# Kernel optimization log

Measured on AMD Instinct MI355X. Metric: run time of the kernel, lower is better.

## Reference

```python
import jax, jax.numpy as jnp
from jax import lax

D_MODEL = 1024
BATCH = 32
SEQ = 256
DEPTH = 2
DEC_BATCH = 2
DEC_SEQ = 2048
PAST_LEN = 512

GRID_W = 64
HEAD_DIM = 64
GROUP_WIDTH = D_MODEL // 4
CONV_CH = GROUP_WIDTH
MLA_HEADS = GROUP_WIDTH // HEAD_DIM
MLA_NOPE = 64
MLA_ROPE = 32
MLA_V = GROUP_WIDTH // MLA_HEADS
MLA_Q_LORA = 192
MLA_KV_LORA = 128
GQA_HEADS = GROUP_WIDTH // HEAD_DIM
GQA_KV_HEADS = 2
SWA_HEADS = GROUP_WIDTH // HEAD_DIM
SWA_KV_HEADS = 2
WINDOW = 128
Q_BLOCK = 128
D_FF = 2816
ROPE_THETA = 10000.0
EPS = 1e-6
NEG_INF = -1e30
ATTN_SCALE = HEAD_DIM ** -0.5
MLA_SCALE = (MLA_NOPE + MLA_ROPE) ** -0.5
IN_SIZES = (3 * CONV_CH, MLA_Q_LORA, MLA_KV_LORA, MLA_ROPE, GQA_HEADS * HEAD_DIM,
            2 * GQA_KV_HEADS * HEAD_DIM, SWA_HEADS * HEAD_DIM, 2 * SWA_KV_HEADS * HEAD_DIM)
IN_COLS = sum(IN_SIZES)
IN_SPLITS = tuple(sum(IN_SIZES[:i + 1]) for i in range(len(IN_SIZES) - 1))


def rmsnorm(x, g):
    xf = x.astype(jnp.float32)
    y = xf * lax.rsqrt(jnp.mean(xf * xf, axis=-1, keepdims=True) + EPS)
    return (y * g.astype(jnp.float32)).astype(x.dtype)


def conv3(x, w):
    xp = jnp.pad(x, ((0, 0), (1, 1), (0, 0)))
    return xp[:, :-2] * w[0] + xp[:, 1:-1] * w[1] + xp[:, 2:] * w[2]


def axial_tables(T, dim):
    rows = T // GRID_W
    row = jnp.repeat(jnp.arange(rows, dtype=jnp.float32), GRID_W)
    col = jnp.tile(jnp.arange(GRID_W, dtype=jnp.float32), rows)
    half = dim // 2
    inv = jnp.power(ROPE_THETA, -jnp.arange(0, half, 2, dtype=jnp.float32) / half)
    ar = row[:, None] * inv
    ac = col[:, None] * inv
    return (jnp.cos(ar)[:, None, :], jnp.sin(ar)[:, None, :], jnp.cos(ac)[:, None, :], jnp.sin(ac)[:, None, :])


def rope_half(x, c, s):
    x1, x2 = jnp.split(x, 2, axis=-1)
    return jnp.concatenate([x1 * c - x2 * s, x2 * c + x1 * s], axis=-1)


def axial_rope(x, tables):
    cr, sr, cc, sc = tables
    xr, xc = jnp.split(x.astype(jnp.float32), 2, axis=-1)
    return jnp.concatenate([rope_half(xr, cr, sr), rope_half(xc, cc, sc)], axis=-1).astype(x.dtype)


def group_heads(q, kvh):
    B, T, H, d = q.shape
    return q.reshape(B, T, kvh, H // kvh, d)


def blocked_attention(qs, ks, vs, scale, sink=None):
    B, T, KVH, G, _ = qs[0].shape
    nb = T // Q_BLOCK
    qb = tuple(jnp.moveaxis(q.reshape(B, nb, Q_BLOCK, *q.shape[2:]), 1, 0) for q in qs)
    sizes = [k.shape[1] for k in ks]

    def one(qblk):
        logits = [jnp.einsum('bqkgd,bskd->bkgqs', qi, ki).astype(jnp.float32) * scale for qi, ki in zip(qblk, ks)]
        if sink is not None:
            logits.append(jnp.broadcast_to(sink.reshape(KVH, G)[None, :, :, None, None].astype(jnp.float32),
                                           (B, KVH, G, Q_BLOCK, 1)))
        p = jax.nn.softmax(jnp.concatenate(logits, axis=-1), axis=-1)
        outs = []
        off = 0
        for vi, n in zip(vs, sizes):
            outs.append(jnp.einsum('bkgqs,bskd->bqkgd', p[..., off:off + n].astype(vi.dtype), vi))
            off += n
        return sum(outs[1:], outs[0])

    o = lax.map(one, qb)
    return jnp.moveaxis(o, 0, 1).reshape(B, T, -1)


def windowed_attention(q, k, v, q_ctx, k_ctx, v_ctx, sink, scale):
    B, T, KVH, G, Dh = q.shape
    nb = T // Q_BLOCK
    W3 = 3 * Q_BLOCK

    def band(a):
        ab = jnp.pad(a, ((0, 0), (Q_BLOCK, Q_BLOCK), (0, 0), (0, 0))).reshape(B, nb + 2, Q_BLOCK, KVH, a.shape[-1])
        return jnp.concatenate([ab[:, :-2], ab[:, 1:-1], ab[:, 2:]], axis=2)

    kw, vw = band(k), band(v)
    qb = q.reshape(B, nb, Q_BLOCK, KVH, G, Dh)
    qcb = q_ctx.reshape(B, nb, Q_BLOCK, KVH, G, Dh)
    qpos = jnp.arange(nb)[:, None, None] * Q_BLOCK + jnp.arange(Q_BLOCK)[None, :, None]
    kpos = jnp.arange(nb)[:, None, None] * Q_BLOCK - Q_BLOCK + jnp.arange(W3)[None, None, :]
    valid = (jnp.abs(kpos - qpos) <= WINDOW) & (kpos >= 0) & (kpos < T)
    s_loc = jnp.einsum('bnqkgd,bnskd->bnkgqs', qb, kw).astype(jnp.float32) * scale
    s_loc = jnp.where(valid[None, :, None, None], s_loc, NEG_INF)
    s_ctx = jnp.einsum('bnqkgd,bskd->bnkgqs', qcb, k_ctx).astype(jnp.float32) * scale
    s_sink = jnp.broadcast_to(sink.reshape(KVH, G)[None, None, :, :, None, None].astype(jnp.float32),
                              (B, nb, KVH, G, Q_BLOCK, 1))
    p = jax.nn.softmax(jnp.concatenate([s_loc, s_ctx, s_sink], axis=-1), axis=-1)
    L = k_ctx.shape[1]
    out = (jnp.einsum('bnkgqs,bnskd->bnqkgd', p[..., :W3].astype(vw.dtype), vw)
           + jnp.einsum('bnkgqs,bskd->bnqkgd', p[..., W3:W3 + L].astype(v_ctx.dtype), v_ctx))
    return out.reshape(B, T, KVH * G * Dh)


def mla_kv(ckv, kpe, w_kv_b):
    B, S, _ = ckv.shape
    kv = (ckv @ w_kv_b).reshape(B, S, MLA_HEADS, MLA_NOPE + MLA_V)
    k_nope, v = jnp.split(kv, [MLA_NOPE], axis=-1)
    k = jnp.concatenate([k_nope, jnp.broadcast_to(kpe, (B, S, MLA_HEADS, MLA_ROPE)).astype(k_nope.dtype)], axis=-1)
    return k, v


def layer(x, cond, lp, cache=None, ropes=None):
    B, T, _ = x.shape
    mod = (jax.nn.silu(cond) @ lp['w_ada'] + lp['b_ada'])[:, None, :]
    sh1, sc1, g1, sh2, sc2, g2 = jnp.split(mod, 6, axis=-1)
    h = rmsnorm(x, lp['norm1']) * (1 + sc1) + sh1
    proj = h @ lp['w_in']
    pa, pcq, pckv, pkpe, pq_c, pkv_c, pq_d, pkv_d = jnp.split(proj, IN_SPLITS, axis=-1)
    xa, gb, gc = jnp.split(pa, 3, axis=-1)
    y_a = gb * conv3(gc * xa, lp['conv_a'])
    cq = rmsnorm(pcq, lp['mla_q_norm'])
    q = (cq @ lp['mla_wq_b']).reshape(B, T, MLA_HEADS, MLA_NOPE + MLA_ROPE)
    q_nope, q_pe = jnp.split(q, [MLA_NOPE], axis=-1)
    ckv = rmsnorm(pckv, lp['mla_kv_norm'])
    kpe = pkpe[:, :, None, :]
    qc = rmsnorm(pq_c.reshape(B, T, GQA_HEADS, HEAD_DIM), lp['gqa_q_norm'])
    kc, vc = jnp.split(pkv_c.reshape(B, T, 2 * GQA_KV_HEADS, HEAD_DIM), 2, axis=2)
    kc = rmsnorm(kc, lp['gqa_k_norm'])
    qd = pq_d.reshape(B, T, SWA_HEADS, HEAD_DIM)
    kd, vd = jnp.split(pkv_d.reshape(B, T, 2 * SWA_KV_HEADS, HEAD_DIM), 2, axis=2)
    q_mla_raw = jnp.concatenate([q_nope, q_pe], axis=-1)[:, :, :, None, :]
    if cache is None:
        k_m, v_m = mla_kv(ckv, kpe, lp['mla_wkv_b'])
        y_b = blocked_attention((q_mla_raw,), (k_m,), (v_m,), MLA_SCALE)
        y_c = blocked_attention((group_heads(qc, GQA_KV_HEADS),), (kc,), (vc,), ATTN_SCALE)
        y_d = blocked_attention((group_heads(qd, SWA_KV_HEADS),), (kd,), (vd,), ATTN_SCALE, lp['swa_sink'])
        new = (ckv, pkpe, kc, vc, kd, vd)
    else:
        ckv_x, kpe_x, kc_x, vc_x, kd_x, vd_x = cache
        rope64, rope32 = ropes
        q_mla_rot = jnp.concatenate([q_nope, axial_rope(q_pe, rope32)], axis=-1)[:, :, :, None, :]
        k_l, v_l = mla_kv(ckv, axial_rope(kpe, rope32), lp['mla_wkv_b'])
        k_x, v_x = mla_kv(ckv_x, kpe_x[:, :, None, :], lp['mla_wkv_b'])
        y_b = blocked_attention((q_mla_rot, q_mla_raw), (k_l, k_x), (v_l, v_x), MLA_SCALE)
        y_c = blocked_attention((group_heads(axial_rope(qc, rope64), GQA_KV_HEADS), group_heads(qc, GQA_KV_HEADS)),
                                (axial_rope(kc, rope64), kc_x), (vc, vc_x), ATTN_SCALE)
        y_d = windowed_attention(group_heads(axial_rope(qd, rope64), SWA_KV_HEADS), axial_rope(kd, rope64), vd,
                                 group_heads(qd, SWA_KV_HEADS), kd_x, vd_x, lp['swa_sink'], ATTN_SCALE)
        new = None
    y = jnp.concatenate([y_a, y_b, y_c, y_d], axis=-1) @ lp['w_out']
    x = x + g1 * y
    h = rmsnorm(x, lp['norm2']) * (1 + sc2) + sh2
    u = conv3(h @ lp['w_up'], lp['conv_ff'])
    ua, ub = jnp.split(u, 2, axis=-1)
    x = x + g2 * ((jax.nn.silu(ua) * ub) @ lp['w_down'])
    return x, new


def setup_inputs(seed: int = 0) -> dict:
    key = jax.random.key(seed)
    ks = iter(jax.random.split(key, 32))
    nrm = lambda shape, s: jax.random.normal(next(ks), shape, jnp.float32) * s
    gain = lambda shape: 1.0 + nrm(shape, 0.05)
    L = DEPTH
    return {
        'x_prompt': nrm((BATCH, SEQ, D_MODEL), 1.0),
        'x_sample': nrm((DEC_BATCH, DEC_SEQ, D_MODEL), 1.0),
        'cache_mla_ckv': nrm((DEC_BATCH, L, PAST_LEN, MLA_KV_LORA), 1.0),
        'cache_mla_kpe': nrm((DEC_BATCH, L, PAST_LEN, MLA_ROPE), 1.0),
        'cache_gqa_k': nrm((DEC_BATCH, L, PAST_LEN, GQA_KV_HEADS, HEAD_DIM), 1.0),
        'cache_gqa_v': nrm((DEC_BATCH, L, PAST_LEN, GQA_KV_HEADS, HEAD_DIM), 1.0),
        'cache_swa_k': nrm((DEC_BATCH, L, PAST_LEN, SWA_KV_HEADS, HEAD_DIM), 1.0),
        'cache_swa_v': nrm((DEC_BATCH, L, PAST_LEN, SWA_KV_HEADS, HEAD_DIM), 1.0),
        'c': nrm((DEC_BATCH, D_MODEL), 1.0),
        'c_ctx': nrm((D_MODEL,), 1.0),
        'w_ada': nrm((L, D_MODEL, 6 * D_MODEL), D_MODEL ** -0.5),
        'b_ada': nrm((L, 6 * D_MODEL), 0.01),
        'norm1': gain((L, D_MODEL)),
        'w_in': nrm((L, D_MODEL, IN_COLS), D_MODEL ** -0.5),
        'conv_a': nrm((L, 3, CONV_CH), 0.5),
        'mla_q_norm': gain((L, MLA_Q_LORA)),
        'mla_wq_b': nrm((L, MLA_Q_LORA, MLA_HEADS * (MLA_NOPE + MLA_ROPE)), MLA_Q_LORA ** -0.5),
        'mla_kv_norm': gain((L, MLA_KV_LORA)),
        'mla_wkv_b': nrm((L, MLA_KV_LORA, MLA_HEADS * (MLA_NOPE + MLA_V)), MLA_KV_LORA ** -0.5),
        'gqa_q_norm': gain((L, HEAD_DIM)),
        'gqa_k_norm': gain((L, HEAD_DIM)),
        'swa_sink': nrm((L, SWA_HEADS), 0.5),
        'w_out': nrm((L, D_MODEL, D_MODEL), D_MODEL ** -0.5),
        'norm2': gain((L, D_MODEL)),
        'w_up': nrm((L, D_MODEL, 2 * D_FF), D_MODEL ** -0.5),
        'conv_ff': nrm((L, 3, 2 * D_FF), 0.5),
        'w_down': nrm((L, D_FF, D_MODEL), D_FF ** -0.5),
        'final_norm': gain((D_MODEL,)),
    }


def reference(x_prompt, x_sample, cache_mla_ckv, cache_mla_kpe, cache_gqa_k, cache_gqa_v, cache_swa_k, cache_swa_v,
              c, c_ctx, w_ada, b_ada, norm1, w_in, conv_a, mla_q_norm, mla_wq_b, mla_kv_norm, mla_wkv_b,
              gqa_q_norm, gqa_k_norm, swa_sink, w_out, norm2, w_up, conv_ff, w_down, final_norm):
    T_lat = x_sample.shape[1]
    ropes = (axial_tables(T_lat, HEAD_DIM), axial_tables(T_lat, MLA_ROPE))
    xp, xs = x_prompt, x_sample
    states = []
    for l in range(DEPTH):
# ... rest of the reference not shown
```

## Files before the change

### kernel.hip

```cpp
#include <hip/hip_runtime.h>
#include <hip/hip_cooperative_groups.h>
#include <cstdio>
#include <cstdint>
namespace cg = cooperative_groups;

namespace pg8 {
#define PG8_LAS __attribute__((address_space(3)))
typedef unsigned short bf16_t;
typedef short bf16x8 __attribute__((ext_vector_type(8)));
typedef float f32x4 __attribute__((ext_vector_type(4)));
typedef unsigned u32x4 __attribute__((ext_vector_type(4)));
constexpr int BM = 256, BK = 64, HALF = 128, HTB = HALF * BK * 2, STAGE_BYTES = 8 * HTB, NXCD = 8, WGM = 8;

__host__ __device__ __forceinline__ int lds_byte(int r, int c) { const int st = (r >> 4) * 2 + (c >> 5), rr = r & 15, cc = c & 31, ob = rr * 64 + cc * 2; return st * 1024 + (ob ^ (((ob >> 9) & 1) << 5)); }
__host__ __device__ __forceinline__ void stage_rc(int b, int& R, int& C) { const int st = b / 1024, sb = b % 1024, swz = sb ^ (((sb >> 9) & 1) << 5); R = (st >> 1) * 16 + swz / 64; C = (st & 1) * 32 + (swz % 64) / 2; }
__host__ __device__ __forceinline__ int perm32(int rho) { const int n = rho >> 4, i = rho & 15; return 8 * (i >> 2) + 4 * n + (i & 3); }

struct Unit { int pm, pn; };
struct Gemm { const bf16_t* A; const bf16_t* Bt; int M, N, K; size_t bstep, bhalf; };

struct StaticOrder {
    int nM, nN, nwg, G, c;
    __host__ __device__ __forceinline__ void init(int M, int N, int G_, int c_) { nM = M / BM; nN = N / BM; nwg = nM * nN; G = G_; c = c_; }
    __host__ __device__ __forceinline__ bool next(int i, Unit& u) const {
// ... 27 lines not shown
__device__ __forceinline__ float shx_(float v, int m, int lane) { return __builtin_bit_cast(float, __builtin_amdgcn_ds_bpermute((lane ^ m) << 2, __builtin_bit_cast(int, v))); }
__device__ __forceinline__ void row_scales(const float* SS, int row0, int fr, int fq, float (&rs)[8]) {
    f32x4 t[8];
#pragma unroll
    for (int q = 0; q < 8; ++q) t[q] = *(const f32x4*)(SS + (size_t)(row0 + (q >> 2) * HALF + (q & 3) * 16) * 16 + 4 * fq);
    const int lane = fq * 16 + fr;
#pragma unroll
    for (int q = 0; q < 8; ++q) { float v = (t[q][0] + t[q][1]) + (t[q][2] + t[q][3]); v += shx_(v, 16, lane); v += shx_(v, 32, lane); rs[q] = __builtin_amdgcn_rsqf(v * (1.f / 1024.f) + 1e-6f); }
}
struct EpiBf16RS {
    static constexpr bool PERM = true, AFTER_DRAIN = false;
    bf16_t* O; int ldc; const float* SS; const float* bias; int ldb;
    __device__ __forceinline__ void operator()(const f32x4 (&acc)[2][2][4][2], const Unit& u, int wr, int wc, int fr, int fq) const {
        asm volatile("" : "+v"(fr), "+v"(fq));
        const int cnd = u.pm < 32 ? 0 : 1 + ((u.pm - 32) >> 3);
        const int row0 = u.pm * BM + wr * 64 + fr; const int col0 = u.pn * BM + wc * 32 + 8 * fq;
        const float* bp = bias + (size_t)cnd * ldb + col0;
        f32x4 bv[2][2];
#pragma unroll
        for (int bj = 0; bj < 2; ++bj)
#pragma unroll
            for (int n = 0; n < 2; ++n) bv[bj][n] = *(const f32x4*)(bp + bj * HALF + 4 * n);
        float rsv[8]; row_scales(SS, row0, fr, fq, rsv);
#pragma unroll
        for (int ai = 0; ai < 2; ++ai)
#pragma unroll
            for (int m = 0; m < 4; ++m) { const int row = row0 + ai * HALF + m * 16; const float rs = rsv[ai * 4 + m];
                bf16_t* rowp = O + (size_t)row * ldc + col0;
#pragma unroll
                for (int bj = 0; bj < 2; ++bj) { const f32x4 v0 = acc[ai][bj][m][0] * rs + bv[bj][0], v1 = acc[ai][bj][m][1] * rs + bv[bj][1];
                    u32x4 w; w.x = cvt_pk_bf16(v0[0], v0[1]); w.y = cvt_pk_bf16(v0[2], v0[3]); w.z = cvt_pk_bf16(v1[0], v1[1]); w.w = cvt_pk_bf16(v1[2], v1[3]);
                    *(u32x4*)(rowp + bj * HALF) = w; } }
    }
};
struct EpiResid {
    static constexpr bool PERM = false, AFTER_DRAIN = false;
    const float* r0; const float* r1; float* out; const float* gate;
    bf16_t* XN; float* SS; const float* nrm; const float* sc;
    __device__ __forceinline__ void operator()(const f32x4 (&acc)[2][2][4][2], const Unit& u, int wr, int wc, int fr, int fq) const {
        asm volatile("" : "+v"(fr), "+v"(fq));
        const int cnd = u.pm < 32 ? 0 : 1 + ((u.pm - 32) >> 3);
        const float* gp = gate + cnd * 6144;
        const int col0 = u.pn * BM + wc * 32 + 4 * fq;
        const int rowb = u.pm * BM + wr * 64 + fr;
        const float* rs = (u.pm < 32 ? r0 + (size_t)rowb * 1024 : r1 + (size_t)(rowb - 8192) * 1024) + col0;
        float* op = out + (size_t)rowb * 1024 + col0;
        const bool prep = XN != nullptr;
        f32x4 gv[2][2], hv[2][2];
#pragma unroll
        for (int bj = 0; bj < 2; ++bj)
#pragma unroll
            for (int n = 0; n < 2; ++n) { gv[bj][n] = *(const f32x4*)(gp + col0 + bj * HALF + n * 16);
                hv[bj][n] = (f32x4){0.f, 0.f, 0.f, 0.f};
                if (prep) hv[bj][n] = *(const f32x4*)(nrm + col0 + bj * HALF + n * 16) * (1.f + *(const f32x4*)(sc + cnd * 6144 + col0 + bj * HALF + n * 16)); }
        f32x4 xc[2][2], xn[2][2];
#pragma unroll
        for (int bj = 0; bj < 2; ++bj)
#pragma unroll
            for (int n = 0; n < 2; ++n) xc[bj][n] = *(const f32x4*)(rs + bj * HALF + n * 16);
#pragma unroll
        for (int it = 0; it < 8; ++it) { const int ai = it >> 2, m = it & 3; const size_t ro = (size_t)(ai * HALF + m * 16) * 1024;
            if (it < 7) { const int ai2 = (it + 1) >> 2, m2 = (it + 1) & 3; const size_t ro2 = (size_t)(ai2 * HALF + m2 * 16) * 1024;
#pragma unroll
                for (int bj = 0; bj < 2; ++bj)
#pragma unroll
                    for (int n = 0; n < 2; ++n) xn[bj][n] = *(const f32x4*)(rs + ro2 + bj * HALF + n * 16); }
            float ssq = 0.f;
#pragma unroll
            for (int bj = 0; bj < 2; ++bj)
#pragma unroll
                for (int n = 0; n < 2; ++n) { const f32x4 v = xc[bj][n] + gv[bj][n] * acc[ai][bj][m][n];
                    *(f32x4*)(op + ro + bj * HALF + n * 16) = v;
                    if (prep) { ssq += (v[0] * v[0] + v[1] * v[1]) + (v[2] * v[2] + v[3] * v[3]); const f32x4 h = v * hv[bj][n];
                        unsigned w0 = cvt_pk_bf16(h[0], h[1]), w1 = cvt_pk_bf16(h[2], h[3]);
                        typedef unsigned u32x2_ __attribute__((ext_vector_type(2)));
                        *(u32x2_*)(XN + (size_t)(rowb + ai * HALF + m * 16) * 1024 + col0 + bj * HALF + n * 16) = (u32x2_){w0, w1}; } }
            if (prep) { const int lane = fq * 16 + fr; ssq += shx_(ssq, 16, lane); ssq += shx_(ssq, 32, lane);
                if (fq == 0) SS[(size_t)(rowb + ai * HALF + m * 16) * 16 + u.pn * 4 + wc] = ssq; }
#pragma unroll
            for (int bj = 0; bj < 2; ++bj)
#pragma unroll
                for (int n = 0; n < 2; ++n) xc[bj][n] = xn[bj][n];
        }
    }
};

__device__ __forceinline__ float dpp_ror1(float v) { return __builtin_bit_cast(float, __builtin_amdgcn_mov_dpp(__builtin_bit_cast(int, v), 0x121, 0xf, 0xf, false)); }
__device__ __forceinline__ float dpp_ror15(float v) { return __builtin_bit_cast(float, __builtin_amdgcn_mov_dpp(__builtin_bit_cast(int, v), 0x12f, 0xf, 0xf, false)); }
struct EpiUpGate {
    static constexpr bool PERM = true, AFTER_DRAIN = false;
    bf16_t* ACT; const float* SS; const float* bias; int ldb; const float* cw; float* HALO; PG8_LAS unsigned char* xb;
    __device__ __forceinline__ void operator()(f32x4 (&acc)[2][2][4][2], const Unit& u, int wr, int wc, int fr, int fq) const {
        asm volatile("" : "+v"(fr), "+v"(fq));
        const int cnd = u.pm < 32 ? 0 : 1 + ((u.pm - 32) >> 3);
        const bool samp = u.pm >= 32;
        const int j0 = u.pn * HALF + wc * 32 + 8 * fq;
        const int row0 = u.pm * BM + wr * 64 + fr;
        { const float* bp = bias + (size_t)cnd * ldb + j0;
          f32x4 bv[2][2];
#pragma unroll
          for (int bj = 0; bj < 2; ++bj)
#pragma unroll
              for (int n = 0; n < 2; ++n) bv[bj][n] = *(const f32x4*)(bp + bj * 2816 + 4 * n);
          float rsv[8]; row_scales(SS, row0, fr, fq, rsv);
#pragma unroll
          for (int ai = 0; ai < 2; ++ai)
#pragma unroll
              for (int m = 0; m < 4; ++m) { const float rs = rsv[ai * 4 + m];
#pragma unroll
                  for (int bj = 0; bj < 2; ++bj)
#pragma unroll
                      for (int n = 0; n < 2; ++n) acc[ai][bj][m][n] = acc[ai][bj][m][n] * rs + bv[bj][n]; } }
        PG8_LAS f32x4* WL = (PG8_LAS f32x4*)(xb + 8192);
        if (fr == 0) {
            f32x4 wt[2][2][3];
#pragma unroll
            for (int n = 0; n < 2; ++n)
#pragma unroll
                for (int bj = 0; bj < 2; ++bj)
#pragma unroll
                    for (int k = 0; k < 3; ++k) wt[n][bj][k] = *(const f32x4*)(cw + k * 5632 + bj * 2816 + j0 + 4 * n);
#pragma unroll
            for (int n = 0; n < 2; ++n)
#pragma unroll
                for (int bj = 0; bj < 2; ++bj)
#pragma unroll
                    for (int k = 0; k < 3; ++k) WL[((((wr * 4 + wc) * 4 + fq) * 2 + n) * 2 + bj) * 3 + k] = wt[n][bj][k];
        }
        PG8_LAS f32x4* XB = (PG8_LAS f32x4*)xb;
        const int wv = wr * 4 + wc, pw = (wr ^ 1) * 4 + wc;
        if (fr == 0) {
#pragma unroll
            for (int ai = 0; ai < 2; ++ai)
#pragma unroll
                for (int bj = 0; bj < 2; ++bj)
#pragma unroll
                    for (int n = 0; n < 2; ++n) XB[((wv * 4 + ai * 2) * 2 + bj) * 8 + 2 * fq + n] = acc[ai][bj][0][n]; }
        if (fr == 15) {
#pragma unroll
            for (int ai = 0; ai < 2; ++ai)
#pragma unroll
                for (int bj = 0; bj < 2; ++bj)
#pragma unroll
                    for (int n = 0; n < 2; ++n) XB[((wv * 4 + ai * 2 + 1) * 2 + bj) * 8 + 2 * fq + n] = acc[ai][bj][3][n]; }
        asm volatile("s_waitcnt lgkmcnt(0)" ::: "memory"); __builtin_amdgcn_s_barrier(); asm volatile("" ::: "memory");
        float* hb = HALO + (size_t)(samp ? u.pm - 32 : 0) * 4 * 5632;
#pragma unroll
        for (int ai = 0; ai < 2; ++ai) {
            const bool has_ab = !(wr == 0 && ai == 0), has_bl = !(wr == 1 && ai == 1);
            const int wab = (wr == 0) ? 1 : (ai == 0 ? 1 : 3), wbl = (wr == 0) ? (ai == 0 ? 0 : 2) : 2;
            unsigned pk[4][4];
#pragma unroll
            for (int n = 0; n < 2; ++n) {
                f32x4 ca[4];
#pragma unroll
                for (int bj = 0; bj < 2; ++bj) {
                    const PG8_LAS f32x4* wlp = WL + ((((wr * 4 + wc) * 4 + fq) * 2 + n) * 2 + bj) * 3;
                    const f32x4 w0 = wlp[0], w1 = wlp[1], w2 = wlp[2];
                    f32x4 ab = (f32x4){0.f, 0.f, 0.f, 0.f}, bl = ab;
                    if (has_ab) ab = XB[((pw * 4 + wab) * 2 + bj) * 8 + 2 * fq + n];
                    if (has_bl) bl = XB[((pw * 4 + wbl) * 2 + bj) * 8 + 2 * fq + n];
#pragma unroll
                    for (int m = 0; m < 4; ++m) {
                        f32x4 cvm;
#pragma unroll
                        for (int i = 0; i < 4; ++i) {
// ... 184 lines not shown
    const int iv = __builtin_bit_cast(int, v);
    const float a = __builtin_bit_cast(float, __builtin_amdgcn_readlane(iv, 0)), b = __builtin_bit_cast(float, __builtin_amdgcn_readlane(iv, 16)),
                c = __builtin_bit_cast(float, __builtin_amdgcn_readlane(iv, 32)), d = __builtin_bit_cast(float, __builtin_amdgcn_readlane(iv, 48));
    return (a + b) + (c + d);
}
__device__ __forceinline__ float dot4(f32x4 a) { return (a[0] * a[0] + a[1] * a[1]) + (a[2] * a[2] + a[3] * a[3]); }
__device__ __forceinline__ f32x4 shfl4(f32x4 v, int m, int lane) { return (f32x4){shx(v[0], m, lane), shx(v[1], m, lane), shx(v[2], m, lane), shx(v[3], m, lane)}; }

__device__ __forceinline__ void transpose_item(const float* W, int N, bf16* WT, int ldk, int row_off, int k_off, float scale, LAS float* scr, int item, int lane) {
    const int nblk = (N + 63) / 64, kb = item / nblk, nb = item % nblk, k0 = 64 * kb, n0 = 64 * nb;
    const bool act = n0 + lane < N;
    const float* wp = W + (size_t)k0 * N + n0 + lane;
    float v[64];
#pragma unroll
    for (int i = 0; i < 64; ++i) v[i] = act ? wp[(size_t)i * N] : 0.f;
#pragma unroll
    for (int i = 0; i < 64; ++i) scr[i * 65 + lane] = v[i] * scale;
    asm volatile("s_waitcnt lgkmcnt(0)" ::: "memory");
    const int c = lane & 7;
#pragma unroll
    for (int j = 0; j < 8; ++j) { const int n = (lane >> 3) + 8 * j; const LAS float* s = scr + (8 * c) * 65 + n;
        u32x4 o; o.x = pk2(s[0 * 65], s[1 * 65]); o.y = pk2(s[2 * 65], s[3 * 65]); o.z = pk2(s[4 * 65], s[5 * 65]); o.w = pk2(s[6 * 65], s[7 * 65]);
        if (n0 + n < N) *(u32x4*)(WT + (size_t)(row_off + n0 + n) * ldk + k_off + k0 + 8 * c) = o; }
    asm volatile("s_waitcnt lgkmcnt(0)" ::: "memory");
}

template <class ArgsRef>
__device__ __forceinline__ void wconv(const ArgsRef& a, unsigned char* ws, int l, int sel, int w, int nwk, LAS float* scr, int lane) {
    constexpr int I_IN = 16 * 34, I_OUT = 16 * 16, I_UP = 16 * 88, I_DN = 44 * 16, I_Q = 3 * 6, I_KV = 2 * 8;
    const int n_in = (sel & 1) ? I_IN : 0, n_out = (sel & 2) ? I_OUT : 0, n_up = (sel & 4) ? I_UP : 0, n_dn = (sel & 8) ? I_DN : 0, n_q = (sel & 16) ? I_Q : 0, n_kv = (sel & 32) ? I_KV : 0;
    const int total = n_in + n_out + n_up + n_dn + n_q + n_kv;
    unsigned char* wl = ws + WS_W + l * W_LSTRIDE;
    for (int it = w; it < total; it += nwk) {
        int r = it;
        if (r < n_in) { transpose_item(a.in[13] + (size_t)l * 1024 * INC, INC, (bf16*)(wl + W_IN), 1024, 0, 0, 1.f, scr, r, lane); continue; } r -= n_in;
        if (r < n_out) { transpose_item(a.in[22] + (size_t)l * 1024 * 1024, 1024, (bf16*)(wl + W_OUT), 1024, 0, 0, 1.f, scr, r, lane); continue; } r -= n_out;
        if (r < n_up) { transpose_item(a.in[24] + (size_t)l * 1024 * DUP, DUP, (bf16*)(wl + W_UP), 1024, 0, 0, 1.f, scr, r, lane); continue; } r -= n_up;
        if (r < n_dn) { transpose_item(a.in[26] + (size_t)l * DFF * 1024, 1024, (bf16*)(wl + W_DOWN), DFF, 0, 0, 1.f, scr, r, lane); continue; } r -= n_dn;
        if (r < n_q) { transpose_item(a.in[16] + (size_t)l * 192 * 384, 384, (bf16*)(wl + W_B2), 384, 0, 0, MLAQS, scr, r, lane); continue; } r -= n_q;
        transpose_item(a.in[18] + (size_t)l * 128 * 512, 512, (bf16*)(wl + W_B2), 384, 384, 192, 1.f, scr, r, lane);
    }
}
template <class ArgsRef>
__device__ __forceinline__ void phase0(const ArgsRef& a, LAS unsigned char* lds, int tid, int lane, int wave) {
    unsigned char* ws = a.ws;
    const int G = gridDim.x, bid = blockIdx.x;
    if (bid < 96) {
        LAS float* sl = (LAS float*)(lds + 16384);
        for (int e = tid; e < 3072; e += NT) { const int c = e >> 10, k = e & 1023; const float v = c == 0 ? a.in[9][k] : a.in[8][(c - 1) * 1024 + k]; sl[e] = v / (1.f + __expf(-v)); }
        __syncthreads();
    }
    for (int it = bid; it < 96; it += G) {
        const int l = it / 48, n0 = (it % 48) * 128;
        const float* wa = a.in[10] + (size_t)l * 1024 * 6144;
        const LAS float* sl = (const LAS float*)(lds + 16384);
        float acc[3][2] = {{0.f, 0.f}, {0.f, 0.f}, {0.f, 0.f}};
        const int kb = wave * 128;
#pragma unroll 16
        for (int k = 0; k < 128; ++k) {
            const int kk = kb + k;
            const float2 w = *(const float2*)(wa + (size_t)kk * 6144 + n0 + 2 * lane);
            const float s0 = sl[kk], s1 = sl[1024 + kk], s2 = sl[2048 + kk];
            acc[0][0] += s0 * w.x; acc[0][1] += s0 * w.y; acc[1][0] += s1 * w.x; acc[1][1] += s1 * w.y; acc[2][0] += s2 * w.x; acc[2][1] += s2 * w.y;
        }
        LAS float* red = (LAS float*)lds;
#pragma unroll
        for (int c = 0; c < 3; ++c) { red[(wave * 3 + c) * 128 + 2 * lane] = acc[c][0]; red[(wave * 3 + c) * 128 + 2 * lane + 1] = acc[c][1]; }
        __syncthreads();
        if (tid < 384) { const int c = tid / 128, n = tid % 128; float s = 0.f;
#pragma unroll
            for (int w = 0; w < 8; ++w) s += red[(w * 3 + c) * 128 + n];
            ((float*)(ws + WS_MOD))[(size_t)(l * 3 + c) * 6144 + n0 + n] = s + a.in[11][(size_t)l * 6144 + n0 + n]; }
        __syncthreads();
    }
    if (bid == G - 1) {
        float* rt = (float*)(ws + WS_ROPE);
        for (int e = tid; e < 1024; e += NT) { const int pos = e >> 4, i = e & 15; const float inv = exp2f(-(float)(2 * i) / 32.f * 13.287712379549449f); const float ang = (float)pos * inv;
            rt[e] = __cosf(ang); rt[1024 + e] = __sinf(ang); }
        for (int e = tid; e < 512; e += NT) { const int pos = e >> 3, i = e & 7; const float inv = exp2f(-(float)(2 * i) / 16.f * 13.287712379549449f); const float ang = (float)pos * inv;
            rt[2048 + e] = __cosf(ang); rt[2560 + e] = __sinf(ang); }
    }
    const int gt = bid * NT + tid, NGT = G * NT;
    if (gt < 256) ((unsigned*)(ws + WS_CTL))[gt] = 0u;
    if (gt < 3456) ((unsigned*)(ws + WS_BAR))[gt] = 0u;
    for (int l = 0; l < 2; ++l) {
        bf16* b2 = (bf16*)(ws + WS_W + l * W_LSTRIDE + W_B2);
        for (int ch = gt; ch < 1024 * 48; ch += NGT) { const int n = ch / 48, k = (ch % 48) * 8;
            const bool data = (n < 384 && k < 192) || (n >= 384 && n < 896 && k >= 192 && k < 320);
            if (!data) *(u32x4*)(b2 + (size_t)n * 384 + k) = (u32x4){0u, 0u, 0u, 0u}; }
        bf16* wi = (bf16*)(ws + WS_W + l * W_LSTRIDE + W_IN) + (size_t)INC * 1024;
        for (int ch = gt; ch < 160 * 128; ch += NGT) *(u32x4*)(wi + (size_t)ch * 8) = (u32x4){0u, 0u, 0u, 0u};
    }
    LAS float* scr = (LAS float*)(lds + 28672 + wave * 16640);
    wconv(a, ws, 0, 1 | 2 | 16 | 32, bid * NW + wave, G * NW, scr, lane);
}

__device__ __forceinline__ void prep_phase(const float* x0, const float* x1, const float* nw, const float* mod, int sc_off, bf16* XN, float* SS, int lane, int gw, int NGW) {
    for (int row = gw; row < NTOK; row += NGW) {
        const float* xr = row < NPR ? x0 + (size_t)row * DM : x1 + (size_t)(row - NPR) * DM;
        const int c = row < NPR ? 0 : 1 + ((row - NPR) >> 11);
        const float* mp = mod + c * 6144;
        f32x4 v[4]; float ss = 0.f;
#pragma unroll
        for (int j = 0; j < 4; ++j) { v[j] = *(const f32x4*)(xr + 4 * (lane + 64 * j)); ss += dot4(v[j]); }
        ss = wave_sum(ss, lane);
#pragma unroll
        for (int j = 0; j < 4; ++j) { const int col = 4 * (lane + 64 * j);
            const f32x4 g = *(const f32x4*)(nw + col), sc = *(const f32x4*)(mp + sc_off + col);
            st4bf(XN + (size_t)row * DM + col, v[j] * g * (1.f + sc)); }
        if (lane < 16) SS[(size_t)row * 16 + lane] = lane == 0 ? ss : 0.f;
    }
}
template <class ArgsRef>
__device__ __forceinline__ void bias_phase(const ArgsRef& a, unsigned char* ws, LAS unsigned char* lds, int tid, int lane, int wave) {
    const float* mod = (const float*)(ws + WS_MOD);
    float* BIAS = (float*)(ws + WS_BIAS);
    for (int it = blockIdx.x; it < 62; it += gridDim.x) {
        const int l = it / 31, r = it % 31; const bool up = r >= 9;
        const int N = up ? DUP : INC, n0 = (up ? r - 9 : r) * 256 + 4 * lane;
        const float* W = up ? a.in[24] + (size_t)l * 1024 * DUP : a.in[13] + (size_t)l * 1024 * INC;
        const float* shp = mod + (size_t)l * 3 * 6144 + (up ? 3072 : 0);
        LAS float* sl = (LAS float*)(lds + 32768);
        for (int e = tid; e < 3072; e += NT) sl[e] = shp[(e >> 10) * 6144 + (e & 1023)];
        __syncthreads();
        const bool act = n0 < N;
        f32x4 acc[3] = {(f32x4){0.f, 0.f, 0.f, 0.f}, (f32x4){0.f, 0.f, 0.f, 0.f}, (f32x4){0.f, 0.f, 0.f, 0.f}};
        const int kb = wave * 128;
#pragma unroll 16
        for (int k = 0; k < 128; ++k) { const int kk = kb + k;
            const f32x4 w = act ? *(const f32x4*)(W + (size_t)kk * N + n0) : (f32x4){0.f, 0.f, 0.f, 0.f};
            acc[0] += w * sl[kk]; acc[1] += w * sl[1024 + kk]; acc[2] += w * sl[2048 + kk]; }
        LAS f32x4* red = (LAS f32x4*)lds;
#pragma unroll
        for (int c = 0; c < 3; ++c) red[(wave * 3 + c) * 64 + lane] = acc[c];
        __syncthreads();
        if (tid < 192) { const int c = tid >> 6, ln = tid & 63; f32x4 t = red[c * 64 + ln];
#pragma unroll
            for (int w = 1; w < 8; ++w) t += red[(w * 3 + c) * 64 + ln];
            const int nn = (up ? r - 9 : r) * 256 + 4 * ln;
            if (nn < N) *(f32x4*)(BIAS + (size_t)(l * 3 + c) * NBIAS + (up ? 2304 : 0) + nn) = t;
            else if (!up && nn < 2304) *(f32x4*)(BIAS + (size_t)(l * 3 + c) * NBIAS + nn) = (f32x4){0.f, 0.f, 0.f, 0.f}; }
        __syncthreads();
    }
}

struct P3Ptrs {
    const bf16* PROJ; bf16 *A2, *KPE, *YCAT, *Qc_rot, *Qc_raw, *Kc, *Vc, *Qd_rot, *Qd_raw, *Kd, *Vd;
    const float *conv_a, *gq_mla, *gkv_mla, *gq, *gk, *rope;
    const float *c_ckv, *c_kpe, *c_gk, *c_gv, *c_sk, *c_sv;
    float *o_ckv, *o_kpe, *o_gk, *o_gv, *o_sk, *o_sv;
    int l;
};
__device__ __forceinline__ f32x4 rope64(f32x4 v, int jl, int prow, int pcol, const float* rt, int lane) {
    const f32x4 pr = shfl4(v, 4, lane);
    const int pos = jl < 8 ? prow : pcol, fi = 4 * (jl & 3);
    const f32x4 c = *(const f32x4*)(rt + pos * 16 + fi), s = *(const f32x4*)(rt + 1024 + pos * 16 + fi);
    const float sg = (jl & 4) ? 1.f : -1.f;
    return v * c + pr * s * sg;
}
__device__ __forceinline__ void p3_phase(const P3Ptrs& P, int lane, int gw, int NGW) {
    const int l = P.l;
    for (int row = gw; row < NKR; row += NGW) {
        if (row < NTOK) {
            const bool samp = row >= NPR;
            int b, t, kr, T;
            if (!samp) { b = row >> 8; t = row & 255; kr = row; T = 256; } else { b = (row - NPR) >> 11; t = (row - NPR) & 2047; kr = NPR + b * 2560 + t; T = 2048; }
            const int prow = t >> 6, pcol = t & 63;
// ... 275 lines not shown
#define XB_TOPGEN   3392
#define XCD_BAR_WORDS 3456
#define XB_SPIN_CAP (1u << 20)
__device__ __forceinline__ unsigned xb_ld(unsigned* p)              { return __hip_atomic_load(p, __ATOMIC_RELAXED, __HIP_MEMORY_SCOPE_AGENT); }
__device__ __forceinline__ unsigned xb_add(unsigned* p, unsigned v) { return __hip_atomic_fetch_add(p, v, __ATOMIC_RELAXED, __HIP_MEMORY_SCOPE_AGENT); }
__device__ __forceinline__ unsigned xb_xcc_id() { return (unsigned)__builtin_amdgcn_s_getreg((3 << 11) | 20) & 0xFu; }
#define XB_SPIN(cond, bar) do { unsigned _sp = 0; while (cond) { __builtin_amdgcn_s_sleep(1); \
    if ((++_sp & 255u) == 0u) { if (xb_ld(&(bar)[XB_TMO])) break; if (_sp > XB_SPIN_CAP) { atomicAdd(&(bar)[XB_TMO], 1u); break; } } } } while (0)
struct XcdBarrier { unsigned* bar; unsigned x; volatile LAS unsigned* st; };
__device__ __forceinline__ void xcd_barrier_complete(unsigned* bar, unsigned x, unsigned& nloc, unsigned& nx) {
    const unsigned G = gridDim.x * gridDim.y * gridDim.z;
    unsigned sum, cnt, mine, sp = 0u;
    for (;;) {
        sum = 0u; cnt = 0u; mine = 0u;
#pragma unroll
        for (unsigned j = 0; j < 16; ++j) { const unsigned c = xb_ld(&bar[XB_XCNT(j)]); sum += c; cnt += (c > 0u) ? 1u : 0u; mine = (j == x) ? c : mine; }
        if (sum == G) break;
        __builtin_amdgcn_s_sleep(1);
        if ((++sp & 255u) == 0u) { if (xb_ld(&bar[XB_TMO])) break; if (sp > XB_SPIN_CAP) { atomicAdd(&bar[XB_TMO], 1u); break; } }
    }
    nloc = mine > 0u ? mine : 1u; nx = cnt > 0u ? cnt : 1u;
}
__device__ __forceinline__ void xcd_barrier(const XcdBarrier& b, const int tid_) {
    asm volatile("s_waitcnt vmcnt(0)" ::: "memory");
    __syncthreads();
    if (tid_ == 0) {
        unsigned* bar = b.bar;
        __builtin_amdgcn_s_waitcnt(0);
        unsigned nloc = b.st[0], nx = b.st[1];
        if (nloc == 0u) { xcd_barrier_complete(bar, b.x, nloc, nx); b.st[0] = nloc; b.st[1] = nx; }
        const unsigned old = xb_add(&bar[XB_XSUB(b.x)], 1u);
        const unsigned gen = old / nloc;
        if (old + 1u == (gen + 1u) * nloc) {
            __builtin_amdgcn_fence(__ATOMIC_RELEASE, "agent");
            asm volatile("s_waitcnt vmcnt(0)" ::: "memory");
            const unsigned og = xb_add(&bar[XB_TOP], 1u);
            const unsigned tg = og / nx;
            if (og + 1u == (tg + 1u) * nx) xb_add(&bar[XB_TOPGEN], 1u);
            else XB_SPIN(xb_ld(&bar[XB_TOPGEN]) == tg, bar);
            __builtin_amdgcn_fence(__ATOMIC_ACQUIRE, "agent");
            xb_add(&bar[XB_XGEN(b.x)], 1u);
            asm volatile("s_waitcnt vmcnt(0)" ::: "memory");
        } else {
            XB_SPIN(xb_ld(&bar[XB_XGEN(b.x)]) == gen, bar);
            __builtin_amdgcn_fence(__ATOMIC_ACQUIRE, "agent");
            asm volatile("s_waitcnt vmcnt(0)" ::: "memory");
        }
    }
    __syncthreads();
}

__device__ __forceinline__ int lane_id_volatile() { int l; asm volatile("v_mbcnt_lo_u32_b32 %0, -1, 0\n\tv_mbcnt_hi_u32_b32 %0, -1, %0" : "=v"(l)); return l; }

#ifndef PH
#define PH 0xFFFF
#endif
#define ON(k) ((PH >> (k)) & 1)
#ifndef REP
#define REP 0
#endif
#define NREP(k) (1 + ((REP >> (k)) & 1))
__global__ void __launch_bounds__(NT, 2) mega_fwd(Args a_unused) {
    extern __shared__ __attribute__((aligned(16))) unsigned char lds[];
    cg::grid_group grid = cg::this_grid();
    const int G = gridDim.x, bid = blockIdx.x;
    const int wave_s = __builtin_amdgcn_readfirstlane(threadIdx.x >> 6);
    PG8_LAS unsigned char* ring = (PG8_LAS unsigned char*)lds;
#define PHASE_BEGIN int tid = wave_s * 64 + lane_id_volatile(); asm volatile("" : "+v"(tid)); const CAS Args* ap_ = (const CAS Args*)__builtin_amdgcn_kernarg_segment_ptr(); asm volatile("" : "+s"(ap_)); const CAS Args& a = *ap_; unsigned char* ws = a.ws; float* out = a.out; \
    const int lane = tid & 63, wave = __builtin_amdgcn_readfirstlane(tid >> 6); const int gw = bid * NW + wave, NGW = G * NW, gt = bid * NT + tid, NGT = G * NT; \
    (void)lane; (void)wave; (void)gw; (void)NGW; (void)gt; (void)NGT; (void)out; \
    const float* mod = (const float*)(ws + WS_MOD); const float* rope = (const float*)(ws + WS_ROPE); (void)mod; (void)rope; \
    bf16* XN = (bf16*)(ws + WS_XN); bf16* PROJ = (bf16*)(ws + WS_PROJ); bf16* A2 = (bf16*)(ws + WS_A2); bf16* MQKV = (bf16*)(ws + WS_MQKV); \
    bf16* KPE = (bf16*)(ws + WS_KPE); bf16* YCAT = (bf16*)(ws + WS_YCAT); bf16* ACT = (bf16*)(ws + WS_ACT); bf16* U = (bf16*)(ws + WS_U); \
    bf16* Qc_rot = (bf16*)(ws + WS_QC); bf16* Qc_raw = (bf16*)(ws + WS_QC + QSZ); bf16* Kc = (bf16*)(ws + WS_QC + 2 * QSZ); bf16* Vc = (bf16*)(ws + WS_QC + 2 * QSZ + KSZ); \
    bf16* Qd_rot = (bf16*)(ws + WS_QC + 2 * QSZ + 2 * KSZ); bf16* Qd_raw = Qd_rot + (size_t)NKR * 256; bf16* Kd = Qd_raw + (size_t)NKR * 256; bf16* Vd = Kd + (size_t)NKR * 128; \
    (void)XN; (void)PROJ; (void)A2; (void)MQKV; (void)KPE; (void)YCAT; (void)ACT; (void)U; (void)Qc_rot; (void)Qc_raw; (void)Kc; (void)Vc; (void)Qd_rot; (void)Qd_raw; (void)Kd; (void)Vd;
#define GSYNC() do { const CAS Args* bp_ = (const CAS Args*)__builtin_amdgcn_kernarg_segment_ptr(); asm volatile("" : "+s"(bp_)); XcdBarrier xb_; xb_.bar = (unsigned*)(bp_->ws + WS_BAR); xb_.x = xb_xcc_id(); \
    xb_.st = (volatile LAS unsigned*)((LAS unsigned char*)lds + LDS_CTL + 32); xcd_barrier(xb_, wave_s * 64 + lane_id_volatile()); } while (0)
#define LAYER_VALS const float* modl = mod + (size_t)l * 3 * 6144; unsigned char* wl = ws + WS_W + l * W_LSTRIDE; (void)modl; (void)wl; \
    const float* x0 = l == 0 ? a.in[0] : out; const float* x1 = l == 0 ? a.in[1] : out + (size_t)NPR * DM; (void)x0; (void)x1;

    if (threadIdx.x < 16) ((volatile LAS unsigned*)((LAS unsigned char*)lds + LDS_CTL))[threadIdx.x] = 0u;
    __syncthreads();
    for (int rep = 0; rep < NREP(0); ++rep) {
    if (ON(0)) { PHASE_BEGIN phase0(a, (LAS unsigned char*)lds, tid, lane, wave); }
    if (rep == 0) { grid.sync(); { PHASE_BEGIN if (tid == 0) (void)xb_add((unsigned*)(ws + WS_BAR) + XB_XCNT(xb_xcc_id()), 1u); } } else GSYNC(); }

    if (ON(1)) { PHASE_BEGIN bias_phase(a, ws, (LAS unsigned char*)lds, tid, lane, wave);
        prep_phase(a.in[0], a.in[1], a.in[12], mod, 1024, XN, (float*)(ws + WS_SS1), lane, gw, NGW); }
    GSYNC();
#pragma unroll
    for (int l = 0; l < 2; ++l) {
        for (int rep = 0; rep < NREP(2); ++rep) {
        if (ON(2)) { PHASE_BEGIN LAYER_VALS pg8::Gemm g{XN, (const bf16*)(wl + W_IN), NTOK, INP, DM, 0, 0}; pg8::StaticOrder S; S.init(NTOK, INP, G, bid);
          pg8::EpiBf16RS E{PROJ, INP, (const float*)(ws + WS_SS1), (const float*)(ws + WS_BIAS) + (size_t)l * 3 * NBIAS, NBIAS};
          pg8::gemm_phase<pg8::EpiBf16RS, pg8::StaticOrder, true, true>(ring, g, S, E, tid); }
        GSYNC(); }
        for (int rep = 0; rep < NREP(3); ++rep) {
        if (ON(3)) { PHASE_BEGIN P3Ptrs P; P.PROJ = PROJ; P.A2 = A2; P.KPE = KPE; P.YCAT = YCAT; P.Qc_rot = Qc_rot; P.Qc_raw = Qc_raw; P.Kc = Kc; P.Vc = Vc; P.Qd_rot = Qd_rot; P.Qd_raw = Qd_raw; P.Kd = Kd; P.Vd = Vd;
          P.conv_a = a.in[14]; P.gq_mla = a.in[15]; P.gkv_mla = a.in[17]; P.gq = a.in[19]; P.gk = a.in[20]; P.rope = rope;
          P.c_ckv = a.in[2]; P.c_kpe = a.in[3]; P.c_gk = a.in[4]; P.c_gv = a.in[5]; P.c_sk = a.in[6]; P.c_sv = a.in[7];
          P.o_ckv = out + 12582912; P.o_kpe = out + 14680064; P.o_gk = out + 15204352; P.o_gv = out + 17301504; P.o_sk = out + 19398656; P.o_sv = out + 21495808; P.l = l;
          p3_phase(P, lane, gw, NGW); }
        GSYNC(); }
        for (int rep = 0; rep < NREP(4); ++rep) {
        if (ON(4)) { PHASE_BEGIN LAYER_VALS pg8::Gemm g{A2, (const bf16*)(wl + W_B2), NKR, 1024, 384, 0, 0}; pg8::StaticOrder S; S.init(NKR, 1024, G, bid); pg8::EpiBf16 E{MQKV, 1024};
          pg8::gemm_phase<pg8::EpiBf16, pg8::StaticOrder, true, true>(ring, g, S, E, tid); }
        GSYNC(); }
        for (int rep = 0; rep < NREP(5); ++rep) {
        if (ON(5)) { PHASE_BEGIN AttnBufs B; B.MQKV = MQKV; B.KPE = KPE; B.Qc_rot = Qc_rot; B.Qc_raw = Qc_raw; B.Kc = Kc; B.Vc = Vc; B.Qd_rot = Qd_rot; B.Qd_raw = Qd_raw; B.Kd = Kd; B.Vd = Vd; B.YCAT = YCAT;
          B.sink = a.in[21] + l * 4; B.rope = rope; B.ctr = (unsigned*)(ws + WS_CTL) + 64 * l + 128 * rep;
          attn_phase(B, (LAS unsigned char*)lds, tid, lane, wave); }
        GSYNC(); }
        if (ON(6)) { PHASE_BEGIN LAYER_VALS pg8::Gemm g{YCAT, (const bf16*)(wl + W_OUT), NTOK, DM, DM, 0, 0}; pg8::StaticOrder S; S.init(NTOK, DM, G, bid);
          pg8::EpiResid E{x0, x1, out, modl + 2048, XN, (float*)(ws + WS_SS2), a.in[23] + l * DM, modl + 4096};
          pg8::gemm_phase<pg8::EpiResid, pg8::StaticOrder, true, true>(ring, g, S, E, tid);
          if (l == 0) { const int wk = G > 192 ? bid - 192 : bid, nwk = G > 192 ? G - 192 : G;
            if (wk >= 0) wconv(a, ws, 0, 4 | 8, wk * NW + wave, nwk * NW, (LAS float*)((LAS unsigned char*)lds + wave * 16640), lane); } }
        GSYNC();
        for (int rep = 0; rep < NREP(8); ++rep) {
        if (ON(8)) { PHASE_BEGIN LAYER_VALS pg8::Gemm g{XN, (const bf16*)(wl + W_UP), NTOK, DUP, DM, (size_t)128 * DM * 2, (size_t)DFF * DM * 2}; pg8::StaticOrder S; S.init(NTOK, DUP, G, bid);
          pg8::EpiUpGate E{ACT, (const float*)(ws + WS_SS2), (const float*)(ws + WS_BIAS) + (size_t)l * 3 * NBIAS + 2304, NBIAS, a.in[25] + (size_t)l * 3 * DUP, (float*)(ws + WS_HALO), ring + 131072};
          pg8::gemm_phase<pg8::EpiUpGate, pg8::StaticOrder, true, true>(ring, g, S, E, tid); }
        GSYNC(); }
        if (ON(10)) { PHASE_BEGIN LAYER_VALS pg8::Gemm g{ACT, (const bf16*)(wl + W_DOWN), NTOK, DM, DFF, 0, 0}; pg8::StaticOrder S; S.init(NTOK, DM, G, bid);
          {
            const float* cwl = a.in[25] + (size_t)l * 3 * DUP; const float* HALO = (const float*)(ws + WS_HALO); pg8::Unit hu;
            for (int ui = 0; S.next(ui, hu); ++ui) { if (hu.pm < 32) continue; const int k = hu.pm - 32, pos = k & 7;
                for (int idx = tid; idx < 2 * DFF; idx += NT) { const int which = idx >= DFF ? 1 : 0, j = idx - which * DFF;
                    if (which == 0 ? pos == 0 : pos == 7) continue;
                    const float* Pp = HALO + (size_t)(k * 4 + (which ? 3 : 1)) * DUP; const float* Ep = HALO + (size_t)((which ? k + 1 : k - 1) * 4 + (which ? 0 : 2)) * DUP; const float* wp = cwl + (which ? 2 : 0) * DUP;
                    const float ca = Pp[j] + wp[j] * Ep[j], cb = Pp[DFF + j] + wp[DFF + j] * Ep[DFF + j];
                    const float r = ca * __builtin_amdgcn_rcpf(1.f + __builtin_amdgcn_exp2f(-ca * LOG2E)) * cb;
                    ACT[(size_t)(hu.pm * 256 + (which ? 255 : 0)) * DFF + j] = (bf16)(pk2(r, r) & 0xffffu); } }
            asm volatile("s_waitcnt vmcnt(0)" ::: "memory"); __builtin_amdgcn_fence(__ATOMIC_RELEASE, "agent"); __builtin_amdgcn_fence(__ATOMIC_ACQUIRE, "agent"); __syncthreads(); }
          pg8::EpiResid E{out, out + (size_t)NPR * DM, out, modl + 5120, l == 0 ? XN : nullptr, (float*)(ws + WS_SS1), a.in[12] + DM, mod + (size_t)3 * 6144 + 1024};
          pg8::gemm_phase<pg8::EpiResid, pg8::StaticOrder, true, true>(ring, g, S, E, tid);
          if (l == 0) { const int wk = G > 192 ? bid - 192 : bid, nwk = G > 192 ? G - 192 : G;
            if (wk >= 0) wconv(a, ws, 1, 63, wk * NW + wave, nwk * NW, (LAS float*)((LAS unsigned char*)lds + wave * 16640), lane); } }
        GSYNC();
    }
#ifdef XSYNC
    for (int i = 0; i < XSYNC; ++i) GSYNC();
#endif
    { PHASE_BEGIN
    for (int row = gw; row < NTOK; row += NGW) {
        float* xr = out + (size_t)row * DM;
        f32x4 v[4]; float ss = 0.f;
#pragma unroll
        for (int j = 0; j < 4; ++j) { v[j] = *(const f32x4*)(xr + 4 * (lane + 64 * j)); ss += dot4(v[j]); }
        const float rs = rsqrtf(wave_sum(ss, lane) * (1.f / DM) + EPS);
#pragma unroll
        for (int j = 0; j < 4; ++j) { const int col = 4 * (lane + 64 * j); *(f32x4*)(xr + col) = v[j] * rs * *(const f32x4*)(a.in[27] + col); }
    } }
}

extern "C" void kernel_launch(void* const* d_in, const int* in_sizes, int n_in, void* d_out, int out_size, void* d_ws, size_t ws_size, hipStream_t stream) {
    static int grid = 0;
    if (grid == 0) {
        if (n_in != 28 || ws_size < WS_END) { fprintf(stderr, "kernel_launch: unexpected n_in %d / ws %zu\n", n_in, ws_size); grid = -1; return; }
        int dev = 0, cus = 0, per_cu = 0;
        hipGetDevice(&dev); hipDeviceGetAttribute(&cus, hipDeviceAttributeMultiprocessorCount, dev);
        hipFuncSetAttribute((const void*)mega_fwd, hipFuncAttributeMaxDynamicSharedMemorySize, LDS_BYTES);
        hipOccupancyMaxActiveBlocksPerMultiprocessor(&per_cu, (const void*)mega_fwd, NT, LDS_BYTES);
        if (per_cu < 1) per_cu = 1;
        grid = cus * per_cu;
        (void)hipGetLastError();
    }
    if (grid < 0) return;
    Args a{};
    for (int i = 0; i < 28; ++i) a.in[i] = (const float*)d_in[i];
    a.out = (float*)d_out; a.ws = (unsigned char*)d_ws;
    void* args[] = {&a};
    hipError_t e = hipLaunchCooperativeKernel((const void*)mega_fwd, dim3(grid), dim3(NT), args, LDS_BYTES, stream);
    if (e != hipSuccess) fprintf(stderr, "cooperative launch failed: %s (grid %d)\n", hipGetErrorString(e), grid);
}
```

Baseline: 1.302 ms.

## Fuse final RMSNorm into last down-proj epilogue and trim grid syncs

Adds an epilogue for the last layer's down-projection GEMM that applies the gated residual, writes per-column-tile partial sums of squares, waits on a per-row-block counter until all four column tiles arrive, and then applies the final RMSNorm in registers. This removes the last grid-wide barrier and the separate final normalisation pass over the output. It also splits the bias and prep phases across disjoint block sets, and replaces the initial cooperative grid.sync with a host-side memset of the barrier words. The cost is a spin-wait that depends on all tiles of a row block being co-resident, plus an extra memset launch per call.

```diff
diff --git a/kernel.hip b/kernel.hip
--- a/kernel.hip
+++ b/kernel.hip
@@ -133,6 +133,79 @@
 #pragma unroll
                 for (int n = 0; n < 2; ++n) xc[bj][n] = xn[bj][n];
         }
+    }
+};
+
+struct EpiResidFinal {
+    static constexpr bool PERM = false, AFTER_DRAIN = false;
+    const float* res; float* out; const float* gate; float* SS; const float* fw; unsigned* cnt;
+    __device__ __forceinline__ void operator()(f32x4 (&acc)[2][2][4][2], const Unit& u, int wr, int wc, int fr, int fq) const {
+        asm volatile("" : "+v"(fr), "+v"(fq));
+        const int cnd = u.pm < 32 ? 0 : 1 + ((u.pm - 32) >> 3);
+        const float* gp = gate + cnd * 6144;
+        const int col0 = u.pn * BM + wc * 32 + 4 * fq;
+        const int rowb = u.pm * BM + wr * 64 + fr;
+        const float* rs = res + (size_t)rowb * 1024 + col0;
+        f32x4 gv[2][2];
+#pragma unroll
+        for (int bj = 0; bj < 2; ++bj)
+#pragma unroll
+            for (int n = 0; n < 2; ++n) gv[bj][n] = *(const f32x4*)(gp + col0 + bj * HALF + n * 16);
+        f32x4 xc[2][2], xn[2][2];
+#pragma unroll
+        for (int bj = 0; bj < 2; ++bj)
+#pragma unroll
+            for (int n = 0; n < 2; ++n) xc[bj][n] = *(const f32x4*)(rs + bj * HALF + n * 16);
+#pragma unroll
+        for (int it = 0; it < 8; ++it) { const int ai = it >> 2, m = it & 3;
+            if (it < 7) { const int ai2 = (it + 1) >> 2, m2 = (it + 1) & 3; const size_t ro2 = (size_t)(ai2 * HALF + m2 * 16) * 1024;
+#pragma unroll
+                for (int bj = 0; bj < 2; ++bj)
+#pragma unroll
+                    for (int n = 0; n < 2; ++n) xn[bj][n] = *(const f32x4*)(rs + ro2 + bj * HALF + n * 16); }
+            float ssq = 0.f;
+#pragma unroll
+            for (int bj = 0; bj < 2; ++bj)
+#pragma unroll
+                for (int n = 0; n < 2; ++n) { const f32x4 v = xc[bj][n] + gv[bj][n] * acc[ai][bj][m][n]; acc[ai][bj][m][n] = v;
+                    ssq += (v[0] * v[0] + v[1] * v[1]) + (v[2] * v[2] + v[3] * v[3]); }
+            { const int lane = fq * 16 + fr; ssq += shx_(ssq, 16, lane); ssq += shx_(ssq, 32, lane);
+              if (fq == 0) __hip_atomic_store(SS + (size_t)(rowb + ai * HALF + m * 16) * 16 + u.pn * 4 + wc, ssq, __ATOMIC_RELAXED, __HIP_MEMORY_SCOPE_AGENT); }
+#pragma unroll
+            for (int bj = 0; bj < 2; ++bj)
+#pragma unroll
+                for (int n = 0; n < 2; ++n) xc[bj][n] = xn[bj][n];
+        }
+        asm volatile("s_waitcnt vmcnt(0)" ::: "memory"); __builtin_amdgcn_s_barrier(); asm volatile("" ::: "memory");
+        if (wr == 0 && wc == 0 && fr == 0 && fq == 0) {
+            __builtin_amdgcn_fence(__ATOMIC_RELEASE, "agent"); asm volatile("s_waitcnt vmcnt(0)" ::: "memory");
+            __hip_atomic_fetch_add(cnt + u.pm, 1u, __ATOMIC_RELAXED, __HIP_MEMORY_SCOPE_AGENT);
+            unsigned sp = 0;
+            while (__hip_atomic_load(cnt + u.pm, __ATOMIC_RELAXED, __HIP_MEMORY_SCOPE_AGENT) < 4u) { __builtin_amdgcn_s_sleep(1); if (++sp > (1u << 22)) break; }
+            __builtin_amdgcn_fence(__ATOMIC_ACQUIRE, "agent"); asm volatile("s_waitcnt vmcnt(0)" ::: "memory");
+        }
+        __builtin_amdgcn_s_barrier(); asm volatile("" ::: "memory");
+        float rsv[8];
+        { f32x4 t[8];
+#pragma unroll
+          for (int q = 0; q < 8; ++q) { const float* sp = SS + (size_t)(rowb + (q >> 2) * HALF + (q & 3) * 16) * 16 + 4 * fq;
+              t[q] = (f32x4){__hip_atomic_load(sp, __ATOMIC_RELAXED, __HIP_MEMORY_SCOPE_AGENT), __hip_atomic_load(sp + 1, __ATOMIC_RELAXED, __HIP_MEMORY_SCOPE_AGENT),
+                             __hip_atomic_load(sp + 2, __ATOMIC_RELAXED, __HIP_MEMORY_SCOPE_AGENT), __hip_atomic_load(sp + 3, __ATOMIC_RELAXED, __HIP_MEMORY_SCOPE_AGENT)}; }
+          const int lane = fq * 16 + fr;
+#pragma unroll
+          for (int q = 0; q < 8; ++q) { float v = (t[q][0] + t[q][1]) + (t[q][2] + t[q][3]); v += shx_(v, 16, lane); v += shx_(v, 32, lane); rsv[q] = __builtin_amdgcn_rsqf(v * (1.f / 1024.f) + 1e-6f); } }
+        f32x4 wv[2][2];
+#pragma unroll
+        for (int bj = 0; bj < 2; ++bj)
+#pragma unroll
+            for (int n = 0; n < 2; ++n) wv[bj][n] = *(const f32x4*)(fw + col0 + bj * HALF + n * 16);
+        float* op = out + (size_t)rowb * 1024 + col0;
+#pragma unroll
+        for (int it = 0; it < 8; ++it) { const int ai = it >> 2, m = it & 3; const size_t ro = (size_t)(ai * HALF + m * 16) * 1024;
+#pragma unroll
+            for (int bj = 0; bj < 2; ++bj)
+#pragma unroll
+                for (int n = 0; n < 2; ++n) *(f32x4*)(op + ro + bj * HALF + n * 16) = acc[ai][bj][m][n] * rsv[it] * wv[bj][n]; }
     }
 };
 
@@ -483,7 +556,7 @@
     }
     const int gt = bid * NT + tid, NGT = G * NT;
     if (gt < 256) ((unsigned*)(ws + WS_CTL))[gt] = 0u;
-    if (gt < 3456) ((unsigned*)(ws + WS_BAR))[gt] = 0u;
+    if (gt < 64) ((unsigned*)(ws + WS_CTL))[2048 + gt] = 0u;
     for (int l = 0; l < 2; ++l) {
         bf16* b2 = (bf16*)(ws + WS_W + l * W_LSTRIDE + W_B2);
         for (int ch = gt; ch < 1024 * 48; ch += NGT) { const int n = ch / 48, k = (ch % 48) * 8;
@@ -925,12 +998,18 @@
 
     if (threadIdx.x < 16) ((volatile LAS unsigned*)((LAS unsigned char*)lds + LDS_CTL))[threadIdx.x] = 0u;
     __syncthreads();
+    { PHASE_BEGIN if (tid == 0) (void)xb_add((unsigned*)(ws + WS_BAR) + XB_XCNT(xb_xcc_id()), 1u);
+      if (ws == nullptr) grid.sync(); }
     for (int rep = 0; rep < NREP(0); ++rep) {
     if (ON(0)) { PHASE_BEGIN phase0(a, (LAS unsigned char*)lds, tid, lane, wave); }
-    if (rep == 0) { grid.sync(); { PHASE_BEGIN if (tid == 0) (void)xb_add((unsigned*)(ws + WS_BAR) + XB_XCNT(xb_xcc_id()), 1u); } } else GSYNC(); }
-
-    if (ON(1)) { PHASE_BEGIN bias_phase(a, ws, (LAS unsigned char*)lds, tid, lane, wave);
-        prep_phase(a.in[0], a.in[1], a.in[12], mod, 1024, XN, (float*)(ws + WS_SS1), lane, gw, NGW); }
+    GSYNC(); }
+
+    if (ON(1)) { PHASE_BEGIN
+        if (G > 124) {
+            if (bid < 62) bias_phase(a, ws, (LAS unsigned char*)lds, tid, lane, wave);
+            else prep_phase(a.in[0], a.in[1], a.in[12], mod, 1024, XN, (float*)(ws + WS_SS1), lane, (bid - 62) * NW + wave, (G - 62) * NW);
+        } else { bias_phase(a, ws, (LAS unsigned char*)lds, tid, lane, wave);
+            prep_phase(a.in[0], a.in[1], a.in[12], mod, 1024, XN, (float*)(ws + WS_SS1), lane, gw, NGW); } }
     GSYNC();
 #pragma unroll
     for (int l = 0; l < 2; ++l) {
@@ -977,16 +1056,20 @@
                     const float r = ca * __builtin_amdgcn_rcpf(1.f + __builtin_amdgcn_exp2f(-ca * LOG2E)) * cb;
                     ACT[(size_t)(hu.pm * 256 + (which ? 255 : 0)) * DFF + j] = (bf16)(pk2(r, r) & 0xffffu); } }
             asm volatile("s_waitcnt vmcnt(0)" ::: "memory"); __builtin_amdgcn_fence(__ATOMIC_RELEASE, "agent"); __builtin_amdgcn_fence(__ATOMIC_ACQUIRE, "agent"); __syncthreads(); }
+          if (l == 1 && G >= 192) {
+            pg8::EpiResidFinal E{out, out, modl + 5120, (float*)(ws + WS_SS1), a.in[27], (unsigned*)(ws + WS_CTL) + 2048};
+            pg8::gemm_phase<pg8::EpiResidFinal, pg8::StaticOrder, true, true>(ring, g, S, E, tid);
+          } else {
           pg8::EpiResid E{out, out + (size_t)NPR * DM, out, modl + 5120, l == 0 ? XN : nullptr, (float*)(ws + WS_SS1), a.in[12] + DM, mod + (size_t)3 * 6144 + 1024};
-          pg8::gemm_phase<pg8::EpiResid, pg8::StaticOrder, true, true>(ring, g, S, E, tid);
+          pg8::gemm_phase<pg8::EpiResid, pg8::StaticOrder, true, true>(ring, g, S, E, tid); }
           if (l == 0) { const int wk = G > 192 ? bid - 192 : bid, nwk = G > 192 ? G - 192 : G;
             if (wk >= 0) wconv(a, ws, 1, 63, wk * NW + wave, nwk * NW, (LAS float*)((LAS unsigned char*)lds + wave * 16640), lane); } }
-        GSYNC();
+        if (!(l == 1 && G >= 192)) GSYNC();
     }
 #ifdef XSYNC
     for (int i = 0; i < XSYNC; ++i) GSYNC();
 #endif
-    { PHASE_BEGIN
+    if (G < 192) { PHASE_BEGIN
     for (int row = gw; row < NTOK; row += NGW) {
         float* xr = out + (size_t)row * DM;
         f32x4 v[4]; float ss = 0.f;
@@ -1011,6 +1094,7 @@
         (void)hipGetLastError();
     }
     if (grid < 0) return;
+    if (hipMemsetAsync((char*)d_ws + WS_BAR, 0, XCD_BAR_WORDS * 4, stream) != hipSuccess) { fprintf(stderr, "kernel_launch: memset of the barrier words failed\n"); return; }
     Args a{};
     for (int i = 0; i < 28; ++i) a.in[i] = (const float*)d_in[i];
     a.out = (float*)d_out; a.ws = (unsigned char*)d_ws;
```

Result: no change. 1.279 ms (-1.7%).
